# Performance work log

Measured on AMD Instinct MI355X. Metric: run time of the kernel, lower is better.

## Reference

```python
"""Four-layer conditioned hybrid decoder trunk.

Even layers: one combined input projection whose columns are split between a
Griffin recurrent block (width-4 causal depthwise conv + RG-LRU, GeLU gate
branch) and an xLSTM mLSTM matrix-memory block (chunkwise-parallel,
exponential input gate, sigmoid forget gate, running-max stabiliser). The two
head-group outputs are concatenated and mapped back by one output projection.
Odd layers: stick-breaking attention (no softmax, no positional encoding,
strictly causal), swept in 128-query blocks over the causal key prefix.
Every token mixer is followed by a SwiGLU FFN. Every sub-layer is pre-RMSNorm
with adaLN shift/scale/gate from the per-sequence conditioning vector c.

Inputs:  x (BATCH, SEQ, D_MODEL) float32, c (BATCH, D_MODEL) float32, weights.
Output:  (BATCH, SEQ, D_MODEL).
"""
import jax, jax.numpy as jnp
from jax import lax
import numpy as np

D_MODEL = 2048
BATCH = 2
SEQ = 4096
DEPTH = 4

MIX_WIDTH = D_MODEL
EPS = 1e-6
LRU_WIDTH = MIX_WIDTH // 2
LRU_BLOCKS = 8
LRU_BLOCK_W = LRU_WIDTH // LRU_BLOCKS
CONV_W = 4
LRU_C = 8.0
MLSTM_WIDTH = MIX_WIDTH // 2
MLSTM_HEADS = 4
MLSTM_DV = MLSTM_WIDTH // MLSTM_HEADS
MLSTM_DK = MLSTM_DV // 2
MLSTM_QK = MLSTM_HEADS * MLSTM_DK
MLSTM_CHUNK = 128
AB_IN = 2 * LRU_WIDTH + 2 * MLSTM_QK + 2 * MLSTM_WIDTH + 2 * MLSTM_HEADS
SB_HEADS = 16
SB_HEAD_DIM = MIX_WIDTH // SB_HEADS
SB_BLOCK = 128
FFN_HIDDEN = ((8 * D_MODEL // 3 + 255) // 256) * 256


def rmsnorm(x, g):
    xf = x.astype(jnp.float32)
    y = xf * lax.rsqrt(jnp.mean(xf * xf, axis=-1, keepdims=True) + EPS)
    return (y * g.astype(jnp.float32)).astype(x.dtype)


def causal_depthwise_conv(x, w, b):
    C = x.shape[-1]
    y = lax.conv_general_dilated(x, w[:, None, :], window_strides=(1,), padding=[(CONV_W - 1, 0)],
                                 dimension_numbers=("NWC", "WIO", "NWC"), feature_group_count=C)
    return y + b


def _linear_recurrence_combine(e1, e2):
    a1, b1 = e1
    a2, b2 = e2
    return a1 * a2, a2 * b1 + b2


def rglru(x, gate_w, gate_b, lam):
    B, S, _ = x.shape
    xb = x.reshape(B, S, LRU_BLOCKS, LRU_BLOCK_W)
    g = jnp.einsum("bsnd,gnde->gbsne", xb, gate_w).reshape(2, B, S, LRU_WIDTH) + gate_b[:, None, None, :]
    r = jax.nn.sigmoid(g[0])
    i = jax.nn.sigmoid(g[1])
    log_a = LRU_C * r * jax.nn.log_sigmoid(lam)
    a = jnp.exp(log_a)
    u = jnp.sqrt(-jnp.expm1(2.0 * log_a)) * (i * x)
    _, h = lax.associative_scan(_linear_recurrence_combine, (a, u), axis=1)
    return h


def mlstm_chunkwise(q, k, v, ig, fg):
    B, S, H, _ = q.shape
    L = MLSTM_CHUNK
    NC = S // L

    def chunks(t):
        t = t.reshape((B, NC, L, H) + t.shape[3:])
        return jnp.moveaxis(jnp.moveaxis(t, 1, 0), 3, 2)

    qc = chunks(q)
    kc = chunks(k * (MLSTM_DK ** -0.5))
    vc = chunks(v)
    lic = chunks(ig)
    lfc = chunks(jax.nn.log_sigmoid(fg))
    causal = jnp.tril(jnp.ones((L, L), dtype=bool))

    def step(carry, xs):
        C, n, m = carry
        qb, kb, vb, li, lf = xs
        bcum = jnp.cumsum(lf, axis=-1)
        Dm = jnp.where(causal, bcum[..., :, None] - bcum[..., None, :] + li[..., None, :], -jnp.inf)
        m_inter = bcum + m[..., None]
        m_t = jnp.maximum(m_inter, jnp.max(Dm, axis=-1))
        w_intra = jnp.exp(Dm - m_t[..., None])
        w_inter = jnp.exp(m_inter - m_t)
        s = jnp.einsum("bhtd,bhsd->bhts", qb, kb) * w_intra
        num = jnp.einsum("bhts,bhsv->bhtv", s, vb) + w_inter[..., None] * jnp.einsum("bhvd,bhtd->bhtv", C, qb)
        den = jnp.sum(s, axis=-1) + w_inter * jnp.einsum("bhd,bhtd->bht", n, qb)
        h = num / jnp.maximum(jnp.abs(den), jnp.exp(-m_t))[..., None]
        b_last = bcum[..., -1]
        gk = b_last[..., None] - bcum + li
        m_new = jnp.maximum(b_last + m, jnp.max(gk, axis=-1))
        decay = jnp.exp(b_last + m - m_new)
        wk = jnp.exp(gk - m_new[..., None])
        C_new = decay[..., None, None] * C + jnp.einsum("bhs,bhsv,bhsd->bhvd", wk, vb, kb)
        n_new = decay[..., None] * n + jnp.einsum("bhs,bhsd->bhd", wk, kb)
        return (C_new, n_new, m_new), h

    init = (jnp.zeros((B, H, MLSTM_DV, MLSTM_DK), jnp.float32),
            jnp.zeros((B, H, MLSTM_DK), jnp.float32),
            jnp.zeros((B, H), jnp.float32))
    _, hs = lax.scan(step, init, (qc, kc, vc, lic, lfc))
    return jnp.transpose(hs, (1, 0, 3, 2, 4)).reshape(B, S, H, MLSTM_DV)


def rglru_mlstm_mixer(h, w_in, w_out, conv_w, conv_b, gate_w, gate_b, lam, m_gate_b, m_norm_g):
    B, S, _ = h.shape
    f32 = jnp.float32
    proj = (h @ w_in).astype(f32)
    cuts = np.cumsum([LRU_WIDTH, LRU_WIDTH, MLSTM_QK, MLSTM_QK, MLSTM_WIDTH, MLSTM_WIDTH, MLSTM_HEADS])
    xa, ya, q, k, v, o, ig, fg = jnp.split(proj, cuts, axis=-1)
    xa = causal_depthwise_conv(xa, conv_w.astype(f32), conv_b.astype(f32))
    out_a = rglru(xa, gate_w.astype(f32), gate_b.astype(f32), lam.astype(f32)) * jax.nn.gelu(ya)
    mgb = m_gate_b.astype(f32)
    hb = mlstm_chunkwise(q.reshape(B, S, MLSTM_HEADS, MLSTM_DK), k.reshape(B, S, MLSTM_HEADS, MLSTM_DK),
                         v.reshape(B, S, MLSTM_HEADS, MLSTM_DV), ig + mgb[0], fg + mgb[1])
    hb = hb * lax.rsqrt(jnp.mean(hb * hb, axis=-1, keepdims=True) + EPS)
    hb = hb * m_norm_g.astype(f32).reshape(MLSTM_HEADS, MLSTM_DV)
    out_b = hb.reshape(B, S, MLSTM_WIDTH) * jax.nn.sigmoid(o)
    mix = jnp.concatenate([out_a, out_b], axis=-1).astype(h.dtype)
    return mix @ w_out


def _stick_breaking_block(qb, kp, vp, start):
    z = jnp.einsum("bhtd,bhsd->bhts", qb, kp) * (SB_HEAD_DIM ** -0.5)
    t_idx = start + jnp.arange(qb.shape[2])
    s_idx = jnp.arange(kp.shape[2])
    mask = s_idx[None, :] < t_idx[:, None]
    log_omb = jnp.where(mask, -jax.nn.softplus(z), 0.0)
    rev = lax.cumsum(log_omb, axis=3, reverse=True)
    log_A = jax.nn.log_sigmoid(z) + (rev - log_omb)
    A = jnp.where(mask, jnp.exp(log_A), 0.0)
    return jnp.einsum("bhts,bhsd->bhtd", A, vp)


def stick_breaking_mixer(h, w_qkv, w_out):
    B, S, _ = h.shape
    qkv = (h @ w_qkv).astype(jnp.float32).reshape(B, S, 3, SB_HEADS, SB_HEAD_DIM)
    qkv = jnp.transpose(qkv, (2, 0, 3, 1, 4))
    q, k, v = qkv[0], qkv[1], qkv[2]
    outs = []
    for start in range(0, S, SB_BLOCK):
        end = start + SB_BLOCK
        outs.append(_stick_breaking_block(q[:, :, start:end], k[:, :, :end], v[:, :, :end], start))
    o = jnp.concatenate(outs, axis=2)
    o = jnp.transpose(o, (0, 2, 1, 3)).reshape(B, S, SB_HEADS * SB_HEAD_DIM).astype(h.dtype)
    return o @ w_out


def swiglu(h, w1, w3, w2):
    return (jax.nn.silu(h @ w1) * (h @ w3)) @ w2


def setup_inputs(seed: int = 0) -> dict:
    key = jax.random.key(seed)
    ks = jax.random.split(key, 24)
    f32 = jnp.float32
    ne, no = (DEPTH + 1) // 2, DEPTH // 2

    def nrm(k, shape, scale):
        return jax.random.normal(k, shape, f32) * scale

    u = jax.random.uniform(ks[13], (ne, LRU_WIDTH), f32, 0.9, 0.999)
    mlstm_gate_b = jnp.stack([nrm(ks[14], (ne, MLSTM_HEADS), 0.1),
                              jax.random.uniform(ks[15], (ne, MLSTM_HEADS), f32, 3.0, 6.0)], axis=1)
    return {
        "x": nrm(ks[0], (BATCH, SEQ, D_MODEL), 1.0),
        "c": nrm(ks[1], (BATCH, D_MODEL), 1.0),
        "ada_w": nrm(ks[2], (DEPTH, 2, D_MODEL, 3 * D_MODEL), 0.5 * D_MODEL ** -0.5),
        "ada_b": nrm(ks[3], (DEPTH, 2, 3 * D_MODEL), 0.02),
        "norm_g": 1.0 + nrm(ks[4], (DEPTH, 2, D_MODEL), 0.02),
        "final_g": 1.0 + nrm(ks[5], (D_MODEL,), 0.02),
        "ffn_w1": nrm(ks[6], (DEPTH, D_MODEL, FFN_HIDDEN), D_MODEL ** -0.5),
        "ffn_w3": nrm(ks[7], (DEPTH, D_MODEL, FFN_HIDDEN), D_MODEL ** -0.5),
        "ffn_w2": nrm(ks[8], (DEPTH, FFN_HIDDEN, D_MODEL), FFN_HIDDEN ** -0.5),
        "ab_w_in": nrm(ks[9], (ne, D_MODEL, AB_IN), D_MODEL ** -0.5),
        "ab_w_out": nrm(ks[10], (ne, MIX_WIDTH, D_MODEL), MIX_WIDTH ** -0.5),
        "lru_conv_w": nrm(ks[11], (ne, CONV_W, LRU_WIDTH), CONV_W ** -0.5),
        "lru_conv_b": nrm(ks[12], (ne, LRU_WIDTH), 0.02),
        "lru_gate_w": nrm(ks[16], (ne, 2, LRU_BLOCKS, LRU_BLOCK_W, LRU_BLOCK_W), LRU_BLOCK_W ** -0.5),
        "lru_gate_b": nrm(ks[17], (ne, 2, LRU_WIDTH), 0.02),
        "lru_lambda": jnp.log(u) - jnp.log1p(-u),
        "mlstm_gate_b": mlstm_gate_b,
        "mlstm_norm_g": 1.0 + nrm(ks[18], (ne, MLSTM_WIDTH), 0.02),
        "sb_w_qkv": nrm(ks[19], (no, D_MODEL, 3 * SB_HEADS * SB_HEAD_DIM), D_MODEL ** -0.5),
        "sb_w_out": nrm(ks[20], (no, SB_HEADS * SB_HEAD_DIM, D_MODEL), (SB_HEADS * SB_HEAD_DIM) ** -0.5),
    }


def reference(x, c, ada_w, ada_b, norm_g, final_g, ffn_w1, ffn_w3, ffn_w2,
              ab_w_in, ab_w_out, lru_conv_w, lru_conv_b, lru_gate_w, lru_gate_b, lru_lambda,
              mlstm_gate_b, mlstm_norm_g, sb_w_qkv, sb_w_out):
    c_act = jax.nn.silu(c)
    for layer in range(DEPTH):
        j = layer // 2
        shift, scale, gate = jnp.split(c_act @ ada_w[layer, 0] + ada_b[layer, 0], 3, axis=-1)
        hn = rmsnorm(x, norm_g[layer, 0]) * (1.0 + scale[:, None, :]) + shift[:, None, :]
        if layer % 2 == 0:
            y = rglru_mlstm_mixer(hn, ab_w_in[j], ab_w_out[j], lru_conv_w[j], lru_conv_b[j],
                                  lru_gate_w[j], lru_gate_b[j], lru_lambda[j],
                                  mlstm_gate_b[j], mlstm_norm_g[j])
        else:
            y = stick_breaking_mixer(hn, sb_w_qkv[j], sb_w_out[j])
        x = x + gate[:, None, :] * y
        shift, scale, gate = jnp.split(c_act @ ada_w[layer, 1] + ada_b[layer, 1], 3, axis=-1)
        hn = rmsnorm(x, norm_g[layer, 1]) * (1.0 + scale[:, None, :]) + shift[:, None, :]
        x = x + gate[:, None, :] * swiglu(hn, ffn_w1[layer], ffn_w3[layer], ffn_w2[layer])
    return rmsnorm(x, final_g)
```

## Files before the change

kernel.hip:

```cpp
#include <hip/hip_runtime.h>
#include <cstdio>
#include <cstdint>

constexpr int NWAVES = 8;
constexpr int BATCH = 2, SEQ = 4096, DM = 2048, DEPTH = 4, M = BATCH * SEQ;
constexpr int LRU_W = 1024, NBLK = 8, BW = 128;
constexpr int MLW = 1024, MH = 4, DV = 256, DK = 128, MQK = 512, CH = 128, NCH = SEQ / CH;
constexpr int AB_IN = 5128, AB_IN_PAD = 5376;
constexpr int SBH = 16, SBD = 128;
constexpr int FF = 5632;
constexpr float EPS = 1e-6f;
constexpr float LOG2E = 1.4426950408889634f, LN2 = 0.6931471805599453f;

constexpr size_t MiB = 1u << 20;
constexpr size_t WS_CTL = 0, CTL_ZERO_BYTES = 1 * MiB;
constexpr size_t WS_MOD = 1 * MiB;
constexpr size_t WS_WABIN = 2 * MiB;
constexpr size_t WS_WABOUT = 44 * MiB;
constexpr size_t WS_WQKV = 60 * MiB;
constexpr size_t WS_WSBO = 108 * MiB;
constexpr size_t WS_W13 = 124 * MiB;
constexpr size_t WS_W2 = 300 * MiB;
constexpr size_t WS_HN = 388 * MiB;
constexpr size_t WS_P0 = 420 * MiB;
constexpr size_t WS_IG = 516 * MiB;
constexpr size_t WS_MIX = 517 * MiB;
constexpr size_t WS_ACT = 549 * MiB;
constexpr size_t WS_DC = 637 * MiB;
constexpr size_t WS_CIN = 669 * MiB;
constexpr size_t WS_SMALL = 685 * MiB;
constexpr size_t WS_HLOC = 686 * MiB;
constexpr size_t WS_PCUM = 718 * MiB;
constexpr size_t WS_AGG = 750 * MiB;
constexpr size_t WS_HTMP = 752 * MiB;
constexpr size_t WS_END = 784 * MiB;
constexpr int CW_BAR = 4096;

constexpr int BIG_BYTES = 147456;
constexpr int MISC_OFF = BIG_BYTES;
constexpr int SM_OFF = BIG_BYTES + 1024;
constexpr int LDS_BYTES = 163840;

namespace pg8 {
#define PG8_LAS __attribute__((address_space(3)))
typedef unsigned short bf16_t;
typedef short bf16x8 __attribute__((ext_vector_type(8)));
typedef float f32x4 __attribute__((ext_vector_type(4)));
typedef unsigned u32x4 __attribute__((ext_vector_type(4)));
constexpr int BM = 256, BK = 64, HALF = 128, HTB = HALF * BK * 2  , STAGE_BYTES = 8 * HTB, NXCD = 8, WGM = 8;

__host__ __device__ __forceinline__ int lds_byte(int r, int c) { const int st = (r >> 4) * 2 + (c >> 5), rr = r & 15, cc = c & 31, ob = rr * 64 + cc * 2; return st * 1024 + (ob ^ (((ob >> 9) & 1) << 5)); }
__host__ __device__ __forceinline__ void stage_rc(int b, int& R, int& C) { const int st = b / 1024, sb = b % 1024, swz = sb ^ (((sb >> 9) & 1) << 5); R = (st >> 1) * 16 + swz / 64; C = (st & 1) * 32 + (swz % 64) / 2; }
__host__ __device__ __forceinline__ int perm32(int rho) { const int n = rho >> 4, i = rho & 15; return 8 * (i >> 2) + 4 * n + (i & 3); }

struct Unit { int pm, pn; };
struct Gemm { const bf16_t* A; const bf16_t* Bt; int M, N, K; };

struct StaticOrder {
    int nM, nN, nwg, G, c;
    __host__ __device__ void init(int M, int N, int G_, int c_) { nM = M / BM; nN = N / BM; nwg = nM * nN; G = G_; c = c_; }
    __host__ __device__ bool next(int i, Unit& u) const {
        const long L = (long)i * G + c; if (L >= nwg) return false;
        int wgid = (int)L; { const int q = nwg / NXCD, r = nwg % NXCD, xcd = wgid % NXCD, off = wgid / NXCD; wgid = (xcd < r ? xcd * (q + 1) : r * (q + 1) + (xcd - r) * q) + off; }
        const int nig = WGM * nN, gid = wgid / nig, fm = gid * WGM, gsz = (nM - fm) < WGM ? (nM - fm) : WGM;
        u.pm = fm + ((wgid % nig) % gsz); u.pn = (wgid % nig) / gsz; return true;
    }
    __device__ __forceinline__ void a_ready(const Unit&) const {}
    __device__ __forceinline__ void done(const Unit&) const {}
};

__device__ __forceinline__ unsigned cvt_pk_bf16(float lo, float hi) { unsigned r; asm volatile("v_cvt_pk_bf16_f32 %0, %1, %2" : "=v"(r) : "v"(lo), "v"(hi)); return r; }
typedef float f32x2 __attribute__((ext_vector_type(2)));
__device__ __forceinline__ u32x4 pack8(f32x4 v0, f32x4 v1) { u32x4 w; w.x = cvt_pk_bf16(v0[0], v0[1]); w.y = cvt_pk_bf16(v0[2], v0[3]); w.z = cvt_pk_bf16(v1[0], v1[1]); w.w = cvt_pk_bf16(v1[2], v1[3]); return w; }

struct EpiBf16Split {
    static constexpr bool PERM = true, AFTER_DRAIN = false;
    bf16_t* O; int ldc; int split_cols; size_t split_stride; float scale0;
    __device__ __forceinline__ void operator()(const f32x4 (&acc)[2][2][4][2], const Unit& u, int wr, int wc, int fr, int fq) const {
        const int row0 = u.pm * BM + wr * 64 + fr; int colt = u.pn * BM; bf16_t* base = O;
        float sc = 1.f; { const int t = colt / split_cols; base += (size_t)t * split_stride; colt -= t * split_cols; if (t == 0) sc = scale0; }
        const int col0 = colt + wc * 32 + 8 * fq;
#pragma unroll
        for (int ai = 0; ai < 2; ++ai)
#pragma unroll
            for (int m = 0; m < 4; ++m) { bf16_t* rowp = base + (size_t)(row0 + ai * HALF + m * 16) * ldc + col0;
#pragma unroll
                for (int bj = 0; bj < 2; ++bj) { *(u32x4*)(rowp + bj * HALF) = pack8(acc[ai][bj][m][0] * sc, acc[ai][bj][m][1] * sc); } }
    }
};

struct EpiResid {
    static constexpr bool PERM = true, AFTER_DRAIN = false;
    const float* base; float* out; const float* gate0;
    __device__ __forceinline__ void operator()(const f32x4 (&acc)[2][2][4][2], const Unit& u, int wr, int wc, int fr, int fq) const {
        const int row0 = u.pm * BM + wr * 64 + fr, col0 = u.pn * BM + wc * 32 + 8 * fq;
        const float* gp = gate0 + (u.pm >= 16 ? 6144 : 0) + col0;
        f32x4 gv[2][2];
#pragma unroll
        for (int bj = 0; bj < 2; ++bj)
#pragma unroll
            for (int n = 0; n < 2; ++n) gv[bj][n] = *(const f32x4*)(gp + bj * HALF + 4 * n);
#pragma unroll
        for (int ai = 0; ai < 2; ++ai)
#pragma unroll
            for (int m = 0; m < 4; ++m) { const size_t off = (size_t)(row0 + ai * HALF + m * 16) * 2048 + col0;
#pragma unroll
                for (int bj = 0; bj < 2; ++bj)
#pragma unroll
                    for (int n = 0; n < 2; ++n) { const f32x4 b = *(const f32x4*)(base + off + bj * HALF + 4 * n); *(f32x4*)(out + off + bj * HALF + 4 * n) = b + gv[bj][n] * acc[ai][bj][m][n]; }
                if (m & 1) asm volatile("" ::: "memory"); }
    }
};

struct EpiSwiGLU {
    static constexpr bool PERM = true, AFTER_DRAIN = false;
    bf16_t* O;
    static __device__ __forceinline__ f32x4 silu_mul(f32x4 a, f32x4 b) { f32x4 r;
#pragma unroll
// ... 231 lines not shown
#pragma unroll
        for (unsigned j = 0; j < 16; ++j) { const unsigned c = xb_ld(&bar[XB_XCNT(j)]); sum += c; cnt += (c > 0u) ? 1u : 0u; mine = (j == x) ? c : mine; }
        if (sum == G) break;
        __builtin_amdgcn_s_sleep(1);
        if ((++sp & 255u) == 0u) { if (xb_ld(&bar[XB_TMO])) break; if (sp > XB_SPIN_CAP) { atomicAdd(&bar[XB_TMO], 1u); break; } }
    }
    nloc = mine > 0u ? mine : 1u; nx = cnt > 0u ? cnt : 1u;
}

__device__ __forceinline__ void xcd_barrier(const XcdBarrier& b) {
    asm volatile("s_waitcnt vmcnt(0)" ::: "memory");
    __syncthreads();
    if (threadIdx.x == 0) {
        unsigned* bar = b.bar;
        __builtin_amdgcn_s_waitcnt(0);
        unsigned nloc = b.st[0], nx = b.st[1];
        if (nloc == 0u) { xcd_barrier_complete(bar, b.x, nloc, nx); b.st[0] = nloc; b.st[1] = nx; }
        const unsigned old = xb_add(&bar[XB_XSUB(b.x)], 1u);
        const unsigned gen = old / nloc;
        if (old + 1u == (gen + 1u) * nloc) {
            __builtin_amdgcn_fence(__ATOMIC_RELEASE, "agent");
            asm volatile("s_waitcnt vmcnt(0)" ::: "memory");
            const unsigned og = xb_add(&bar[XB_TOP], 1u);
            const unsigned tg = og / nx;
            if (og + 1u == (tg + 1u) * nx) xb_add(&bar[XB_TOPGEN], 1u);
            else XB_SPIN(xb_ld(&bar[XB_TOPGEN]) == tg, bar);
            __builtin_amdgcn_fence(__ATOMIC_ACQUIRE, "agent");
            xb_add(&bar[XB_XGEN(b.x)], 1u);
            asm volatile("s_waitcnt vmcnt(0)" ::: "memory");
        } else {
            XB_SPIN(xb_ld(&bar[XB_XGEN(b.x)]) == gen, bar);
            __builtin_amdgcn_fence(__ATOMIC_ACQUIRE, "agent");
            asm volatile("s_waitcnt vmcnt(0)" ::: "memory");
        }
    }
    __syncthreads();
}


struct Args { const float* in[20]; float* out; unsigned char* ws; };
typedef const __attribute__((address_space(4))) Args* KArgs;

__device__ __forceinline__ void transpose_item(const float* W, int K, int N, bf16* WT, int mode, LAS float* scr, int item, int lane) {
    const int nblk = (N + 31) / 32, kb = item / nblk, nb = item % nblk, k0 = 64 * kb, n0 = 32 * nb;
    const int nn = n0 + (lane & 31); const bool ok = nn < N;
#pragma unroll 8
    for (int i = 0; i < 32; ++i) { const int kk = 2 * i + (lane >> 5); scr[kk * 33 + (lane & 31)] = ok ? W[(size_t)(k0 + kk) * N + nn] : 0.f; }
    LDS_WAIT(); asm volatile("" ::: "memory");
    const int c = lane & 7;
    int r0 = n0; if (mode) r0 = 256 * (n0 >> 7) + (n0 & 127) + (mode == 2 ? 128 : 0);
#pragma unroll
    for (int j = 0; j < 4; ++j) { const int n = (lane >> 3) + 8 * j; const LAS float* s = scr + (8 * c) * 33 + n;
        v4u o; o.x = pk2(s[0 * 33], s[1 * 33]); o.y = pk2(s[2 * 33], s[3 * 33]); o.z = pk2(s[4 * 33], s[5 * 33]); o.w = pk2(s[6 * 33], s[7 * 33]);
        if (n0 + n < N) *(GAS v4u*)(WT + (size_t)(r0 + n) * K + k0 + 8 * c) = o; }
    LDS_WAIT(); asm volatile("" ::: "memory");
}

__device__ __forceinline__ void p0_prologue(KArgs args, LAS unsigned char* lds, int tid, int lane, int wave, int vcu, int G) {
    unsigned char* ws = args->ws;
    const int bx = blockIdx.x;
    if (bx < 192) {
        LAS float* cs = (LAS float*)lds;
        LAS float* red = (LAS float*)(lds + 16384);
        const float* c = args->in[1];
        for (int i = tid; i < 4096; i += 512) { const float v = c[i]; cs[i] = v / (1.f + __expf(-v)); }
        __syncthreads();
        const int mat = bx / 24, cg = bx % 24;
        const float* Wp = args->in[2] + (size_t)mat * 2048 * 6144 + cg * 256 + lane * 4;
        f32x4 a0 = {0.f, 0.f, 0.f, 0.f}, a1 = {0.f, 0.f, 0.f, 0.f};
        const int kbeg = wave * 256;
#pragma unroll 8
        for (int k = kbeg; k < kbeg + 256; ++k) { const f32x4 w = *(const GAS f32x4*)(Wp + (size_t)k * 6144); const float c0 = cs[k], c1 = cs[2048 + k]; a0 += c0 * w; a1 += c1 * w; }
        *(LAS f32x4*)(red + (wave * 2 + 0) * 256 + lane * 4) = a0; *(LAS f32x4*)(red + (wave * 2 + 1) * 256 + lane * 4) = a1;
        __syncthreads();
        { const int b = tid >> 8, col = tid & 255; float s = args->in[3][mat * 6144 + cg * 256 + col];
#pragma unroll
          for (int w = 0; w < 8; ++w) s += red[(w * 2 + b) * 256 + col];
          ((float*)(ws + WS_MOD))[(mat * 2 + b) * 6144 + cg * 256 + col] = s; }
        __syncthreads();
    }
    LAS float* scr = (LAS float*)(lds + wave * 16384);
    const int gw = vcu * NWAVES + wave, NGW = G * NWAVES;
    constexpr int I_ABIN = 32 * 161, I_SQ = 32 * 64, I_QKV = 32 * 192, I_W1 = 32 * 176, I_W2 = 88 * 64;
    constexpr int NITEMS = 2 * (I_ABIN + 2 * I_SQ + I_QKV) + 4 * (2 * I_W1 + I_W2);
    for (int it = gw; it < NITEMS; it += NGW) {
        int r = it;
        if (r < 2 * I_ABIN) { const int j = r / I_ABIN; transpose_item(args->in[9] + (size_t)j * 2048 * AB_IN, 2048, AB_IN, (bf16*)(ws + WS_WABIN) + (size_t)j * AB_IN_PAD * 2048, 0, scr, r % I_ABIN, lane); continue; } r -= 2 * I_ABIN;
        if (r < 2 * I_SQ) { const int j = r / I_SQ; transpose_item(args->in[10] + (size_t)j * 2048 * 2048, 2048, 2048, (bf16*)(ws + WS_WABOUT) + (size_t)j * 2048 * 2048, 0, scr, r % I_SQ, lane); continue; } r -= 2 * I_SQ;
        if (r < 2 * I_QKV) { const int j = r / I_QKV; transpose_item(args->in[18] + (size_t)j * 2048 * 6144, 2048, 6144, (bf16*)(ws + WS_WQKV) + (size_t)j * 6144 * 2048, 0, scr, r % I_QKV, lane); continue; } r -= 2 * I_QKV;
        if (r < 2 * I_SQ) { const int j = r / I_SQ; transpose_item(args->in[19] + (size_t)j * 2048 * 2048, 2048, 2048, (bf16*)(ws + WS_WSBO) + (size_t)j * 2048 * 2048, 0, scr, r % I_SQ, lane); continue; } r -= 2 * I_SQ;
        if (r < 4 * I_W1) { const int l = r / I_W1; transpose_item(args->in[6] + (size_t)l * 2048 * FF, 2048, FF, (bf16*)(ws + WS_W13) + (size_t)l * 2 * FF * 2048, 1, scr, r % I_W1, lane); continue; } r -= 4 * I_W1;
        if (r < 4 * I_W1) { const int l = r / I_W1; transpose_item(args->in[7] + (size_t)l * 2048 * FF, 2048, FF, (bf16*)(ws + WS_W13) + (size_t)l * 2 * FF * 2048, 2, scr, r % I_W1, lane); continue; } r -= 4 * I_W1;
        { const int l = r / I_W2; transpose_item(args->in[8] + (size_t)l * FF * 2048, FF, 2048, (bf16*)(ws + WS_W2) + (size_t)l * 2048 * FF, 0, scr, r % I_W2, lane); }
    }
}

__device__ __forceinline__ void norm_phase(const float* xin, const float* g, const float* mod  , bf16* HN, int lane, int gw, int NGW) {
    int curb = -1; f32x4 gs[8], sh[8];
    for (int row = gw; row < M; row += NGW) {
        const int b = row >= SEQ ? 1 : 0;
        if (b != curb) { curb = b;
#pragma unroll
            for (int j = 0; j < 8; ++j) { const int col = 4 * lane + 256 * j; const f32x4 gg = *(const GAS f32x4*)(g + col), sc = *(const GAS f32x4*)(mod + b * 6144 + 2048 + col); gs[j] = gg * (1.f + sc); sh[j] = *(const GAS f32x4*)(mod + b * 6144 + col); } }
        const GAS f32x4* xr = (const GAS f32x4*)(xin + (size_t)row * DM) + lane;
        f32x4 v[8]; float ss = 0.f;
#pragma unroll
        for (int j = 0; j < 8; ++j) { v[j] = xr[64 * j]; ss += (v[j].x * v[j].x + v[j].y * v[j].y) + (v[j].z * v[j].z + v[j].w * v[j].w); }
        const float rstd = 1.f / sqrtf(wave_sum(ss) * (1.f / DM) + EPS);
        GAS v2u* o8 = (GAS v2u*)(HN + (size_t)row * DM) + lane;
#pragma unroll
        for (int j = 0; j < 8; ++j) { const f32x4 y = v[j] * rstd * gs[j] + sh[j]; v2u w; w.x = pk2(y.x, y.y); w.y = pk2(y.z, y.w); o8[64 * j] = w; }
    }
}
__device__ __forceinline__ void final_norm_phase(const float* xin, const float* g, float* out, int lane, int gw, int NGW) {
    f32x4 gs[8];
#pragma unroll
    for (int j = 0; j < 8; ++j) gs[j] = *(const GAS f32x4*)(g + 4 * lane + 256 * j);
    for (int row = gw; row < M; row += NGW) {
        const GAS f32x4* xr = (const GAS f32x4*)(xin + (size_t)row * DM) + lane;
        f32x4 v[8]; float ss = 0.f;
#pragma unroll
        for (int j = 0; j < 8; ++j) { v[j] = xr[64 * j]; ss += (v[j].x * v[j].x + v[j].y * v[j].y) + (v[j].z * v[j].z + v[j].w * v[j].w); }
        const float rstd = 1.f / sqrtf(wave_sum(ss) * (1.f / DM) + EPS);
        GAS f32x4* o = (GAS f32x4*)(out + (size_t)row * DM) + lane;
#pragma unroll
        for (int j = 0; j < 8; ++j) o[64 * j] = v[j] * rstd * gs[j];
    }
}

struct MixP {
    const float *XA, *IG, *FG; const bf16 *YA, *Qm, *Km, *Vm, *Om; bf16* MIX;
    const float *conv_w, *conv_b, *gate_w, *gate_b, *lam, *mgb, *mng;
    float *DC, *DN, *NIN, *MLOC, *BLAST, *MIN, *HLOC, *PCUM, *AGGP, *AGGH, *HTMP; bf16* CIN;
};

__device__ __forceinline__ void mx1_rglru_unit(const MixP& P, LAS unsigned char* lds, int tid, int b, int n, int c) {
    LAS float* XC = (LAS float*)lds;
    LAS float* AS = (LAS float*)(lds + 65536);
    const int e = tid & 127, tg = tid >> 7, chn = n * 128 + e;
    const size_t rowbase = (size_t)b * SEQ; const int t0 = c * CH;
    {
        float w[4]; for (int j = 0; j < 4; ++j) w[j] = P.conv_w[j * LRU_W + chn];
        const float cb = P.conv_b[chn];
        for (int i = 0; i < 32; ++i) { const int tt = tg * 32 + i, t = t0 + tt; float acc = cb;
#pragma unroll
            for (int j = 0; j < 4; ++j) { const int ts = t - 3 + j; if (ts >= 0) acc += w[j] * P.XA[(rowbase + ts) * LRU_W + chn]; }
            XC[tt * 128 + e] = acc; }
    }
    __syncthreads();
    float ar[32], ai[32];
    { const float br = P.gate_b[chn], bi = P.gate_b[LRU_W + chn];
#pragma unroll
      for (int i = 0; i < 32; ++i) { ar[i] = br; ai[i] = bi; } }
    { const float* Wr = P.gate_w + ((size_t)(0 * NBLK + n) * 128) * 128 + e; const float* Wi = P.gate_w + ((size_t)(1 * NBLK + n) * 128) * 128 + e;
      for (int d = 0; d < 128; ++d) { const float wr = Wr[d * 128], wi = Wi[d * 128];
#pragma unroll
          for (int i = 0; i < 32; ++i) { const float x = XC[(tg * 32 + i) * 128 + d]; ar[i] += x * wr; ai[i] += x * wi; } } }
    __syncthreads();
    { const float ls = logsigmoidf_(P.lam[chn]);
#pragma unroll
      for (int i = 0; i < 32; ++i) { const int tt = tg * 32 + i; const float r = sigmoidf_(ar[i]), ig = sigmoidf_(ai[i]); const float la = 8.f * r * ls; const float a = __expf(la);
          const float mult = sqrtf(-expm1f(2.f * la)); const float xv = XC[tt * 128 + e]; AS[tt * 128 + e] = a; XC[tt * 128 + e] = mult * (ig * xv); } }
    __syncthreads();
    if (tid < 128) { float h = 0.f, pp = 1.f;
        for (int tt = 0; tt < 128; ++tt) { const float a = AS[tt * 128 + e], u = XC[tt * 128 + e]; h = a * h + u; pp *= a; const size_t o = (rowbase + t0 + tt) * LRU_W + chn; P.HLOC[o] = h; P.PCUM[o] = pp; }
        P.AGGP[(b * NCH + c) * LRU_W + chn] = pp; P.AGGH[(b * NCH + c) * LRU_W + chn] = h; }
    __syncthreads();
}

__device__ __forceinline__ void mx3_rglru_unit(const MixP& P, int tid, int b, int c, int half) {
    const int chn = half * 512 + tid;
    float carry = 0.f;
    for (int c2 = 0; c2 < c; ++c2) carry = P.AGGP[(b * NCH + c2) * LRU_W + chn] * carry + P.AGGH[(b * NCH + c2) * LRU_W + chn];
    for (int tt = 0; tt < CH; ++tt) { const size_t row = (size_t)b * SEQ + c * CH + tt; const float h = P.HLOC[row * LRU_W + chn] + P.PCUM[row * LRU_W + chn] * carry;
        const float y = bf2f(P.YA[row * LRU_W + chn]); P.MIX[row * DM + chn] = f2bf(h * gelu_tanh(y)); }
}
// ... 316 lines not shown
    if (wave == 1) { s_nin[lane] = P.NIN[uidx * DK + lane]; s_nin[64 + lane] = P.NIN[uidx * DK + 64 + lane]; }
    const int t = 32 * qb + r32;
    bf16x8 qf[8];
    { const bf16* qp = P.Qm + (rowbase + t) * MQK + h * DK + hi * 8;
#pragma unroll
      for (int d = 0; d < 8; ++d) qf[d] = *(const GAS bf16x8*)(qp + d * 16); }
    __syncthreads();
    const float M2 = s_M2[t], bct = s_bc[t];
    const float wint = __builtin_amdgcn_exp2f(m_in * LOG2E - M2);
    f32x16 acc[4];
#pragma unroll
    for (int i = 0; i < 4; ++i)
#pragma unroll
        for (int r = 0; r < 16; ++r) acc[i][r] = 0.f;
    { const bf16* cp = P.CIN + ((size_t)uidx * DV + 128 * vh + r32) * DK + hi * 8;
#pragma unroll
      for (int vb = 0; vb < 4; ++vb)
#pragma unroll
          for (int d = 0; d < 8; ++d) { const bf16x8 cf = *(const GAS bf16x8*)(cp + (size_t)(32 * vb) * DK + d * 16); acc[vb] = __builtin_amdgcn_mfma_f32_32x32x16_bf16(cf, qf[d], acc[vb], 0, 0, 0); } }
#pragma unroll
    for (int i = 0; i < 4; ++i)
#pragma unroll
        for (int r = 0; r < 16; ++r) acc[i][r] *= wint;
    float qn = 0.f;
#pragma unroll
    for (int d = 0; d < 8; ++d)
#pragma unroll
        for (int j = 0; j < 8; ++j) qn += bf2f((bf16)qf[d][j]) * s_nin[16 * d + 8 * hi + j];
    float den = wint * half_sum(qn), dpart = 0.f;
    const int i16 = lane & 15, q4 = i16 >> 2, p4 = i16 & 3, gb = (lane >> 4) & 1;
    const int vlow0 = ((2 * gb + (p4 >> 1)) ^ hi), vlow1 = vlow0 ^ 2;
    const int vrow0 = 256 * (4 * hi + q4) + 8 * (p4 & 1);
    const LAS unsigned char* Vb = lds + vh * 32768;
    for (int kb = 0; kb <= qb; ++kb) {
        f32x16 p;
#pragma unroll
        for (int r = 0; r < 16; ++r) p[r] = 0.f;
        { const bf16* kp = P.Km + (rowbase + 32 * kb + r32) * MQK + h * DK + hi * 8;
#pragma unroll
          for (int d = 0; d < 8; ++d) { const bf16x8 kf = *(const GAS bf16x8*)(kp + d * 16); p = __builtin_amdgcn_mfma_f32_32x32x16_bf16(kf, qf[d], p, 0, 0, 0); } }
#pragma unroll
        for (int m = 0; m < 4; ++m) { const f32x4 gq = *(const LAS f32x4*)(s_g2 + 32 * kb + 8 * m + 4 * hi);
#pragma unroll
            for (int i = 0; i < 4; ++i) { const int r = 4 * m + i; float w = __builtin_amdgcn_exp2f(gq[i] - M2); if (kb == qb) w = (8 * m + 4 * hi + i <= r32) ? w : 0.f; p[r] *= w; dpart += p[r]; } }
        bf16x8 af[2];
#pragma unroll
        for (int s = 0; s < 2; ++s) { v4u aw; aw.x = cvtpk_s(p[8 * s], p[8 * s + 1]); aw.y = cvtpk_s(p[8 * s + 2], p[8 * s + 3]); aw.z = cvtpk_s(p[8 * s + 4], p[8 * s + 5]); aw.w = cvtpk_s(p[8 * s + 6], p[8 * s + 7]); af[s] = __builtin_bit_cast(bf16x8, aw); }
        const LAS unsigned char* Vk = Vb + 256 * 32 * kb;
#pragma unroll
        for (int s = 0; s < 2; ++s)
#pragma unroll
            for (int vb = 0; vb < 4; ++vb) {
                const int c0 = (((vb ^ q4) << 2) | vlow0), c1 = (((vb ^ q4) << 2) | vlow1);
                const v4i16_t lo = vtr(Vk + vrow0 + 256 * (16 * s) + 16 * c0), hh = vtr(Vk + vrow0 + 256 * (16 * s + 8) + 16 * c1);
                const bf16x8 vf = {lo[0], lo[1], lo[2], lo[3], hh[0], hh[1], hh[2], hh[3]};
                acc[vb] = __builtin_amdgcn_mfma_f32_32x32x16_bf16(vf, af[s], acc[vb], 0, 0, 0);
            }
    }
    den += half_sum(dpart);
    const float mt = bct + M2 * LN2;
    const float scl = 1.f / fmaxf(fabsf(den), __expf(-mt));
    float ss = 0.f;
#pragma unroll
    for (int i = 0; i < 4; ++i)
#pragma unroll
        for (int r = 0; r < 16; ++r) { acc[i][r] *= scl; ss += acc[i][r] * acc[i][r]; }
    ss = half_sum(ss);
    if (hi == 0) s_part[wave * 32 + r32] = ss;
    __syncthreads();
    const float tot = s_part[qb * 32 + r32] + s_part[(4 + qb) * 32 + r32];
    const float rstd = 1.f / sqrtf(tot * (1.f / DV) + EPS);
    { const int vbase = h * DV + 128 * vh + 4 * hi;
      const bf16* op = P.Om + (rowbase + t) * MLW + vbase; bf16* mp = P.MIX + (rowbase + t) * DM + LRU_W + vbase; const float* ng = P.mng + vbase;
#pragma unroll
      for (int vb = 0; vb < 4; ++vb)
#pragma unroll
          for (int g = 0; g < 4; ++g) { const int vo = 32 * vb + 8 * g; const f32x4 n4 = *(const GAS f32x4*)(ng + vo); const v2u ob = *(const GAS v2u*)(op + vo);
              const float o0 = sigmoidf_(bflo(ob.x)), o1 = sigmoidf_(bfhi(ob.x)), o2 = sigmoidf_(bflo(ob.y)), o3 = sigmoidf_(bfhi(ob.y));
              v2u w; w.x = cvtpk_s(acc[vb][4 * g] * rstd * n4.x * o0, acc[vb][4 * g + 1] * rstd * n4.y * o1); w.y = cvtpk_s(acc[vb][4 * g + 2] * rstd * n4.z * o2, acc[vb][4 * g + 3] * rstd * n4.w * o3);
              *(GAS v2u*)(mp + vo) = w; } }
    __syncthreads();
}
}
#ifndef MX1M_UNIT
#define MX1M_UNIT mls::mx1_unit
#endif
#ifndef MX3M_UNIT
#define MX3M_UNIT mls::mx3_unit
#endif

__device__ __forceinline__ KArgs fresh_args() { KArgs p = (KArgs)__builtin_amdgcn_kernarg_segment_ptr(); asm volatile("" : "+s"(p)); return p; }
__device__ __forceinline__ void fill_mixp(MixP& P, KArgs ap, unsigned char* ws, int j) {
    P.XA = (const float*)(ws + WS_P0); P.YA = (const bf16*)(ws + WS_P0 + 32 * MiB); P.Qm = (const bf16*)(ws + WS_P0 + 48 * MiB); P.Km = (const bf16*)(ws + WS_P0 + 56 * MiB);
    P.Vm = (const bf16*)(ws + WS_P0 + 64 * MiB); P.Om = (const bf16*)(ws + WS_P0 + 80 * MiB); P.IG = (const float*)(ws + WS_IG); P.FG = (const float*)(ws + WS_IG + 128 * 1024); P.MIX = (bf16*)(ws + WS_MIX);
    P.conv_w = ap->in[11] + (size_t)j * 4 * LRU_W; P.conv_b = ap->in[12] + (size_t)j * LRU_W; P.gate_w = ap->in[13] + (size_t)j * 2 * NBLK * BW * BW; P.gate_b = ap->in[14] + (size_t)j * 2 * LRU_W;
    P.lam = ap->in[15] + (size_t)j * LRU_W; P.mgb = ap->in[16] + (size_t)j * 2 * MH; P.mng = ap->in[17] + (size_t)j * MLW;
    P.DC = (float*)(ws + WS_DC); P.CIN = (bf16*)(ws + WS_CIN); P.DN = (float*)(ws + WS_SMALL); P.NIN = (float*)(ws + WS_SMALL + 128 * 1024); P.MLOC = (float*)(ws + WS_SMALL + 256 * 1024);
    P.BLAST = (float*)(ws + WS_SMALL + 257 * 1024); P.MIN = (float*)(ws + WS_SMALL + 258 * 1024); P.HLOC = (float*)(ws + WS_HLOC); P.PCUM = (float*)(ws + WS_PCUM);
    P.AGGP = (float*)(ws + WS_AGG); P.AGGH = (float*)(ws + WS_AGG + 256 * 1024); P.HTMP = (float*)(ws + WS_HTMP);
}
__global__ void __launch_bounds__(NWAVES * 64, 2) fwd_kernel(Args args) {
    extern __shared__ __attribute__((aligned(16))) unsigned char lds_raw[];
    LAS unsigned char* lds = (LAS unsigned char*)lds_raw;
    const int tid0 = threadIdx.x; const int wave_s = __builtin_amdgcn_readfirstlane(tid0 >> 6);
    const int G = gridDim.x, bx = blockIdx.x; const int vcu = (G % 8 == 0) ? (bx % 8) * (G / 8) + bx / 8 : bx;
    const int NGW = G * NWAVES;
#define FRESH() const int tid = fresh_tid(wave_s), lane = tid & 63, wave = __builtin_amdgcn_readfirstlane(tid >> 6), gw = vcu * NWAVES + wave; (void)lane; (void)gw; const KArgs ap = fresh_args(); unsigned char* const ws = ap->ws; (void)ws
    volatile LAS unsigned* MISC = (volatile LAS unsigned*)(lds + MISC_OFF);
    if (tid0 < 64) MISC[tid0] = 0u;
    __syncthreads();
    XcdBarrier bar = xcd_barrier_post((unsigned*)(args.ws + WS_CTL) + CW_BAR, MISC + 8);
#define GRID_BAR() do { XcdBarrier b2_ = bar; asm volatile("" : "+s"(b2_.x)); asm volatile("" : "+s"(b2_.bar)); xcd_barrier(b2_); } while (0)

    { FRESH(); p0_prologue(ap, lds, tid, lane, wave, vcu, G); }
    GRID_BAR();

    for (int layer = 0; layer < DEPTH; ++layer) {
        const int j = layer >> 1;
        { FRESH(); norm_phase((layer == 0) ? ap->in[0] : ap->out, ap->in[4] + (size_t)(layer * 2 + 0) * DM, (const float*)(ws + WS_MOD) + (size_t)(layer * 2 + 0) * 2 * 6144, (bf16*)(ws + WS_HN), lane, gw, NGW); }
        GRID_BAR();
        if ((layer & 1) == 0) {
            { FRESH(); pg8::Gemm g{(const bf16*)(ws + WS_HN), (const bf16*)(ws + WS_WABIN) + (size_t)j * AB_IN_PAD * 2048, M, AB_IN_PAD, DM}; pg8::StaticOrder S; S.init(M, AB_IN_PAD, G, bx);
              pg8::EpiInProj E{(float*)(ws + WS_P0), (bf16*)(ws + WS_P0 + 32 * MiB), (bf16*)(ws + WS_P0 + 48 * MiB), (bf16*)(ws + WS_P0 + 56 * MiB), (bf16*)(ws + WS_P0 + 64 * MiB), (bf16*)(ws + WS_P0 + 80 * MiB),
                               (float*)(ws + WS_IG), (float*)(ws + WS_IG + 128 * 1024), 0.08838834764831845f};
              pg8::gemm_phase<pg8::EpiInProj, pg8::StaticOrder, PG8_ALIGN, PG8_SP2>(lds, g, S, E, tid); }
            GRID_BAR();
            { FRESH(); MixP P; fill_mixp(P, ap, ws, j);
              for (int u = vcu; u < 768; u += G) {
                if (u < 256) MX1M_UNIT(P, lds, tid, u >> 7, (u >> 5) & 3, u & 31);
                else { const int r = u - 256; mx1_rglru_unit(P, lds, tid, r >> 8, (r >> 5) & 7, r & 31); }
            } }
            GRID_BAR();
            { FRESH(); MixP P; fill_mixp(P, ap, ws, j); mx2_mlstm(P, lds, tid, vcu * 512 + tid, G * 512); }
            GRID_BAR();
            { FRESH(); MixP P; fill_mixp(P, ap, ws, j);
              for (int u = vcu; u < 384; u += G) {
                if (u < 256) MX3M_UNIT(P, lds, tid, u >> 7, (u >> 5) & 3, u & 31);
                else { const int r = u - 256; mx3_rglru_unit(P, tid, r >> 6, (r >> 1) & 31, r & 1); }
            } }
            GRID_BAR();
        } else {
            { FRESH(); pg8::Gemm g{(const bf16*)(ws + WS_HN), (const bf16*)(ws + WS_WQKV) + (size_t)j * 6144 * 2048, M, 6144, DM}; pg8::StaticOrder S; S.init(M, 6144, G, bx);
              pg8::EpiBf16Split E{(bf16*)(ws + WS_P0), DM, DM, (size_t)M * DM, 0.08838834764831845f * LOG2E};
              pg8::gemm_phase<pg8::EpiBf16Split, pg8::StaticOrder, PG8_ALIGN, PG8_SP2>(lds, g, S, E, tid); }
            GRID_BAR();
            { FRESH(); sba::attn_phase((const bf16*)(ws + WS_P0), (const bf16*)(ws + WS_P0) + (size_t)M * DM, (const bf16*)(ws + WS_P0) + (size_t)2 * M * DM, (bf16*)(ws + WS_MIX), lds, tid, vcu, G); }
            GRID_BAR();
        }
        { FRESH(); const bf16* Bt = ((layer & 1) == 0) ? (const bf16*)(ws + WS_WABOUT) + (size_t)j * 2048 * 2048 : (const bf16*)(ws + WS_WSBO) + (size_t)j * 2048 * 2048;
          pg8::Gemm g{(const bf16*)(ws + WS_MIX), Bt, M, DM, DM}; pg8::StaticOrder S; S.init(M, DM, G, bx);
          pg8::EpiResid E{(layer == 0) ? ap->in[0] : ap->out, ap->out, (const float*)(ws + WS_MOD) + (size_t)(layer * 2 + 0) * 2 * 6144 + 4096};
          pg8::gemm_phase<pg8::EpiResid, pg8::StaticOrder, PG8_ALIGN, PG8_SP2>(lds, g, S, E, tid); }
        GRID_BAR();
        { FRESH(); norm_phase(ap->out, ap->in[4] + (size_t)(layer * 2 + 1) * DM, (const float*)(ws + WS_MOD) + (size_t)(layer * 2 + 1) * 2 * 6144, (bf16*)(ws + WS_HN), lane, gw, NGW); }
        GRID_BAR();
        { FRESH(); pg8::Gemm g{(const bf16*)(ws + WS_HN), (const bf16*)(ws + WS_W13) + (size_t)layer * 2 * FF * 2048, M, 2 * FF, DM}; pg8::StaticOrder S; S.init(M, 2 * FF, G, bx);
          pg8::EpiSwiGLU E{(bf16*)(ws + WS_ACT)};
          pg8::gemm_phase<pg8::EpiSwiGLU, pg8::StaticOrder, PG8_ALIGN, PG8_SP2>(lds, g, S, E, tid); }
        GRID_BAR();
        { FRESH(); pg8::Gemm g{(const bf16*)(ws + WS_ACT), (const bf16*)(ws + WS_W2) + (size_t)layer * 2048 * FF, M, DM, FF}; pg8::StaticOrder S; S.init(M, DM, G, bx);
          pg8::EpiResid E{ap->out, ap->out, (const float*)(ws + WS_MOD) + (size_t)(layer * 2 + 1) * 2 * 6144 + 4096};
          pg8::gemm_phase<pg8::EpiResid, pg8::StaticOrder, PG8_ALIGN, PG8_SP2>(lds, g, S, E, tid); }
        GRID_BAR();
    }
    { FRESH(); final_norm_phase(ap->out, ap->in[5], ap->out, lane, gw, NGW); }
}

extern "C" void kernel_launch(void* const* d_in, const int* in_sizes, int n_in, void* d_out, int out_size, void* d_ws, size_t ws_size, hipStream_t stream) {
    static int grid = 0;
    if (grid == 0) {
        if (n_in != 20 || in_sizes[0] != M * DM || out_size != M * DM || ws_size < WS_END) { fprintf(stderr, "kernel_launch: unexpected shapes: n_in %d in0 %d out %d ws %zu (need %zu); nothing launched\n", n_in, n_in > 0 ? in_sizes[0] : -1, out_size, ws_size, (size_t)WS_END); grid = -1; return; }
        int dev = 0, cus = 0, per_cu = 0;
        if (hipGetDevice(&dev) != hipSuccess || hipDeviceGetAttribute(&cus, hipDeviceAttributeMultiprocessorCount, dev) != hipSuccess) { fprintf(stderr, "kernel_launch: device query failed\n"); grid = -1; return; }
        if (hipFuncSetAttribute((const void*)fwd_kernel, hipFuncAttributeMaxDynamicSharedMemorySize, LDS_BYTES) != hipSuccess) { fprintf(stderr, "kernel_launch: hipFuncSetAttribute failed\n"); grid = -1; return; }
        if (hipOccupancyMaxActiveBlocksPerMultiprocessor(&per_cu, (const void*)fwd_kernel, NWAVES * 64, LDS_BYTES) != hipSuccess || per_cu < 1)
            fprintf(stderr, "kernel_launch: note: occupancy query reports %d workgroups per CU\n", per_cu);
        (void)hipGetLastError();
        grid = cus;
    }
    if (grid < 0) return;
    if (hipMemsetAsync((char*)d_ws + WS_CTL, 0, CTL_ZERO_BYTES, stream) != hipSuccess) { fprintf(stderr, "kernel_launch: memset failed\n"); return; }
    Args a{};
    for (int i = 0; i < 20; ++i) a.in[i] = (const float*)d_in[i];
    a.out = (float*)d_out; a.ws = (unsigned char*)d_ws;
    hipLaunchKernelGGL(fwd_kernel, dim3(grid), dim3(NWAVES * 64), LDS_BYTES, stream, a);
    const hipError_t le = hipPeekAtLastError();
    if (le != hipSuccess) fprintf(stderr, "kernel_launch: launch failed: %s\n", hipGetErrorName(le));
}
```

Before: 4.925 ms.

## Restructure RG-LRU path with MFMA gate projection and chunked scan carries

Measured after the change: 4.442 ms. -9.8%, faster.

```diff
diff --git a/kernel.hip b/kernel.hip
--- a/kernel.hip
+++ b/kernel.hip
@@ -33,7 +33,9 @@
 constexpr size_t WS_PCUM = 718 * MiB;
 constexpr size_t WS_AGG = 750 * MiB;
 constexpr size_t WS_HTMP = 752 * MiB;
-constexpr size_t WS_END = 784 * MiB;
+constexpr size_t WS_WGT = 784 * MiB;
+constexpr size_t WS_CARRY = 785 * MiB;
+constexpr size_t WS_END = 786 * MiB;
 constexpr int CW_BAR = 4096;
 
 constexpr int BIG_BYTES = 147456;
@@ -431,7 +433,7 @@
     LAS float* scr = (LAS float*)(lds + wave * 16384);
     const int gw = vcu * NWAVES + wave, NGW = G * NWAVES;
     constexpr int I_ABIN = 32 * 161, I_SQ = 32 * 64, I_QKV = 32 * 192, I_W1 = 32 * 176, I_W2 = 88 * 64;
-    constexpr int NITEMS = 2 * (I_ABIN + 2 * I_SQ + I_QKV) + 4 * (2 * I_W1 + I_W2);
+    constexpr int NITEMS = 2 * (I_ABIN + 2 * I_SQ + I_QKV) + 4 * (2 * I_W1 + I_W2) + 256;
     for (int it = gw; it < NITEMS; it += NGW) {
         int r = it;
         if (r < 2 * I_ABIN) { const int j = r / I_ABIN; transpose_item(args->in[9] + (size_t)j * 2048 * AB_IN, 2048, AB_IN, (bf16*)(ws + WS_WABIN) + (size_t)j * AB_IN_PAD * 2048, 0, scr, r % I_ABIN, lane); continue; } r -= 2 * I_ABIN;
@@ -440,7 +442,8 @@
         if (r < 2 * I_SQ) { const int j = r / I_SQ; transpose_item(args->in[19] + (size_t)j * 2048 * 2048, 2048, 2048, (bf16*)(ws + WS_WSBO) + (size_t)j * 2048 * 2048, 0, scr, r % I_SQ, lane); continue; } r -= 2 * I_SQ;
         if (r < 4 * I_W1) { const int l = r / I_W1; transpose_item(args->in[6] + (size_t)l * 2048 * FF, 2048, FF, (bf16*)(ws + WS_W13) + (size_t)l * 2 * FF * 2048, 1, scr, r % I_W1, lane); continue; } r -= 4 * I_W1;
         if (r < 4 * I_W1) { const int l = r / I_W1; transpose_item(args->in[7] + (size_t)l * 2048 * FF, 2048, FF, (bf16*)(ws + WS_W13) + (size_t)l * 2 * FF * 2048, 2, scr, r % I_W1, lane); continue; } r -= 4 * I_W1;
-        { const int l = r / I_W2; transpose_item(args->in[8] + (size_t)l * FF * 2048, FF, 2048, (bf16*)(ws + WS_W2) + (size_t)l * 2048 * FF, 0, scr, r % I_W2, lane); }
+        if (r < 4 * I_W2) { const int l = r / I_W2; transpose_item(args->in[8] + (size_t)l * FF * 2048, FF, 2048, (bf16*)(ws + WS_W2) + (size_t)l * 2048 * FF, 0, scr, r % I_W2, lane); continue; } r -= 4 * I_W2;
+        { const int mat = r >> 3; transpose_item(args->in[13] + (size_t)mat * 16384, 128, 128, (bf16*)(ws + WS_WGT) + (size_t)mat * 16384, 0, scr, r & 7, lane); }
     }
 }
 
@@ -923,6 +926,97 @@
     __syncthreads();
 }
 }
+
+namespace rgl {
+using sba::f32x16; using sba::img_off;
+__device__ __forceinline__ float sig_fast(float x) { return __builtin_amdgcn_rcpf(1.f + __builtin_amdgcn_exp2f(-LOG2E * x)); }
+__device__ __forceinline__ void swap_pair(float x, float& ev, float& od) { const unsigned u = __float_as_uint(x); auto rr = __builtin_amdgcn_permlane32_swap(u, u, false, false); ev = __uint_as_float(rr[0]); od = __uint_as_float(rr[1]); }
+
+__device__ __forceinline__ void mx1_unit(const MixP& P, const bf16* WGT  , LAS unsigned char* lds, int tid, int b, int n, int c) {
+    const int lane = tid & 63, wave = __builtin_amdgcn_readfirstlane(tid >> 6), r32 = lane & 31, hi = lane >> 5;
+    LAS float* XC = (LAS float*)lds;
+    LAS unsigned char* XB = lds + 65536;
+    LAS float* s_agg = (LAS float*)(lds + SM_OFF);
+    const size_t rowbase = (size_t)b * SEQ; const int t0 = c * CH;
+    {
+        const int e = tid & 127, tg = tid >> 7, chn = n * 128 + e;
+        const float w0 = P.conv_w[chn], w1 = P.conv_w[LRU_W + chn], w2 = P.conv_w[2 * LRU_W + chn], w3 = P.conv_w[3 * LRU_W + chn], cb = P.conv_b[chn];
+        const int ts = t0 + tg * 32; const float* xp = P.XA + (rowbase + ts) * LRU_W + chn;
+        float x0 = (ts >= 3) ? xp[-3 * LRU_W] : 0.f, x1 = (ts >= 2) ? xp[-2 * LRU_W] : 0.f, x2 = (ts >= 1) ? xp[-1 * LRU_W] : 0.f;
+        LAS unsigned char* xb = XB + 2 * (e & 7);
+#pragma unroll 8
+        for (int i = 0; i < 32; ++i) { const float x3 = xp[(size_t)i * LRU_W]; const float y = cb + w0 * x0 + w1 * x1 + w2 * x2 + w3 * x3; x0 = x1; x1 = x2; x2 = x3;
+            const int tt = tg * 32 + i; XC[tt * 128 + e] = y; *(LAS bf16*)(xb + img_off(tt, e >> 3)) = f2bf(y); }
+    }
+    __syncthreads();
+    const int tb = wave & 3, eh = wave >> 2;
+    f32x16 ar[2], ai[2];
+#pragma unroll
+    for (int i = 0; i < 2; ++i)
+#pragma unroll
+        for (int r = 0; r < 16; ++r) { ar[i][r] = 0.f; ai[i][r] = 0.f; }
+    { const int krt = ((r32 & 3) << 2) | ((r32 >> 2) & 3);
+      const bf16* wr = WGT + ((size_t)(0 * NBLK + n) * 128 + 64 * eh + r32) * 128 + hi * 8; const bf16* wi = WGT + ((size_t)(1 * NBLK + n) * 128 + 64 * eh + r32) * 128 + hi * 8;
+#pragma unroll
+      for (int d = 0; d < 8; ++d) { const bf16x8 xf = *(const LAS bf16x8*)(XB + 256 * (32 * tb + r32) + 16 * ((2 * d + hi) ^ krt));
+#pragma unroll
+          for (int eb = 0; eb < 2; ++eb) { const bf16x8 fr = *(const GAS bf16x8*)(wr + (size_t)(32 * eb) * 128 + d * 16), fi = *(const GAS bf16x8*)(wi + (size_t)(32 * eb) * 128 + d * 16);
+              ar[eb] = __builtin_amdgcn_mfma_f32_32x32x16_bf16(xf, fr, ar[eb], 0, 0, 0); ai[eb] = __builtin_amdgcn_mfma_f32_32x32x16_bf16(xf, fi, ai[eb], 0, 0, 0); } } }
+    float BA[2], BH[2];
+#pragma unroll
+    for (int eb = 0; eb < 2; ++eb) {
+        const int e = 64 * eh + 32 * eb + r32, chn = n * 128 + e;
+        const float br = P.gate_b[chn], bi = P.gate_b[LRU_W + chn], ls8 = 8.f * LOG2E * logsigmoidf_(P.lam[chn]);
+        float qa[4], qh[4];
+#pragma unroll
+        for (int m = 0; m < 4; ++m) { float A = 1.f, H = 0.f;
+#pragma unroll
+            for (int i = 0; i < 4; ++i) { const int r = 4 * m + i, tt = 32 * tb + 8 * m + 4 * hi + i;
+                const float rg = sig_fast(ar[eb][r] + br), ig = sig_fast(ai[eb][r] + bi); const float a = __builtin_amdgcn_exp2f(rg * ls8); const float mult = __builtin_amdgcn_sqrtf(fmaxf(1.f - a * a, 0.f));
+                const float u = mult * (ig * XC[tt * 128 + e]); H = a * H + u; A = A * a; ar[eb][r] = H; ai[eb][r] = A; }
+            qa[m] = A; qh[m] = H; }
+        float PA = 1.f, PH = 0.f;
+#pragma unroll
+        for (int m = 0; m < 4; ++m) { float ea, oa, eh_, oh; swap_pair(qa[m], ea, oa); swap_pair(qh[m], eh_, oh);
+            const float pa_odd = ea * PA, ph_odd = ea * PH + eh_;
+            const float ma = hi ? pa_odd : PA, mh = hi ? ph_odd : PH;
+#pragma unroll
+            for (int i = 0; i < 4; ++i) { const int r = 4 * m + i; ar[eb][r] += ai[eb][r] * mh; ai[eb][r] *= ma; }
+            PA = oa * pa_odd; PH = oa * ph_odd + oh; }
+        BA[eb] = PA; BH[eb] = PH;
+        if (hi == 0) { s_agg[(tb * 128 + e) * 2] = PA; s_agg[(tb * 128 + e) * 2 + 1] = PH; }
+    }
+    __syncthreads();
+#pragma unroll
+    for (int eb = 0; eb < 2; ++eb) {
+        const int e = 64 * eh + 32 * eb + r32, chn = n * 128 + e;
+        float CA = 1.f, CHh = 0.f;
+        for (int t2 = 0; t2 < tb; ++t2) { const float a = s_agg[(t2 * 128 + e) * 2], h = s_agg[(t2 * 128 + e) * 2 + 1]; CHh = a * CHh + h; CA = CA * a; }
+#pragma unroll
+        for (int r = 0; r < 16; ++r) { const int tt = 32 * tb + (r & 3) + 8 * (r >> 2) + 4 * hi; const size_t o = (rowbase + t0 + tt) * LRU_W + chn;
+            P.HLOC[o] = ar[eb][r] + ai[eb][r] * CHh; P.PCUM[o] = ai[eb][r] * CA; }
+        if (tb == 3 && hi == 0) { P.AGGP[(b * NCH + c) * LRU_W + chn] = BA[eb] * CA; P.AGGH[(b * NCH + c) * LRU_W + chn] = BA[eb] * CHh + BH[eb]; }
+    }
+    __syncthreads();
+}
+
+__device__ __forceinline__ void mx2_carry(const MixP& P, float* CARRY, int gtid) {
+    if (gtid < BATCH * LRU_W) { const int b = gtid >> 10, chn = gtid & 1023; float carry = 0.f;
+        for (int c = 0; c < NCH; ++c) { const int o = (b * NCH + c) * LRU_W + chn; CARRY[o] = carry; carry = P.AGGP[o] * carry + P.AGGH[o]; } }
+}
+__device__ __forceinline__ void mx3_unit(const MixP& P, const float* CARRY, int tid, int b, int c, int tq) {
+    typedef float f32x2v __attribute__((ext_vector_type(2)));
+    const int chn = 2 * tid; const f32x2v cr = *(const GAS f32x2v*)(CARRY + (b * NCH + c) * LRU_W + chn);
+    const size_t row0 = (size_t)b * SEQ + c * CH + tq * 32;
+#pragma unroll 4
+    for (int i = 0; i < 32; ++i) { const size_t row = row0 + i; const f32x2v h = *(const GAS f32x2v*)(P.HLOC + row * LRU_W + chn), p = *(const GAS f32x2v*)(P.PCUM + row * LRU_W + chn);
+        const unsigned yy = *(const GAS unsigned*)(P.YA + row * LRU_W + chn);
+        *(GAS unsigned*)(P.MIX + row * DM + chn) = pk2((h.x + p.x * cr.x) * gelu_tanh(bflo(yy)), (h.y + p.y * cr.y) * gelu_tanh(bfhi(yy))); }
+}
+}
+#ifndef MX1R_UNIT
+#define MX1R_UNIT rgl::mx1_unit
+#endif
 #ifndef MX1M_UNIT
 #define MX1M_UNIT mls::mx1_unit
 #endif
@@ -969,15 +1063,15 @@
             { FRESH(); MixP P; fill_mixp(P, ap, ws, j);
               for (int u = vcu; u < 768; u += G) {
                 if (u < 256) MX1M_UNIT(P, lds, tid, u >> 7, (u >> 5) & 3, u & 31);
-                else { const int r = u - 256; mx1_rglru_unit(P, lds, tid, r >> 8, (r >> 5) & 7, r & 31); }
+                else { const int r = u - 256; MX1R_UNIT(P, (const bf16*)(ws + WS_WGT) + (size_t)j * 16 * 16384, lds, tid, r >> 8, (r >> 5) & 7, r & 31); }
             } }
             GRID_BAR();
-            { FRESH(); MixP P; fill_mixp(P, ap, ws, j); mx2_mlstm(P, lds, tid, vcu * 512 + tid, G * 512); }
+            { FRESH(); MixP P; fill_mixp(P, ap, ws, j); mx2_mlstm(P, lds, tid, vcu * 512 + tid, G * 512); rgl::mx2_carry(P, (float*)(ws + WS_CARRY), vcu * 512 + tid); }
             GRID_BAR();
             { FRESH(); MixP P; fill_mixp(P, ap, ws, j);
-              for (int u = vcu; u < 384; u += G) {
+              for (int u = vcu; u < 512; u += G) {
                 if (u < 256) MX3M_UNIT(P, lds, tid, u >> 7, (u >> 5) & 3, u & 31);
-                else { const int r = u - 256; mx3_rglru_unit(P, tid, r >> 6, (r >> 1) & 31, r & 1); }
+                else { const int r = u - 256; rgl::mx3_unit(P, (const float*)(ws + WS_CARRY), tid, r >> 7, (r >> 2) & 31, r & 3); }
             } }
             GRID_BAR();
         } else {
```
